# Kernel tuning notes

Measured on AMD Instinct MI355X. Metric: run time of the kernel, lower is better.

## Reference

```python
"""Hybrid bidirectional encoder trunk: DEPTH layers of parallel head groups (grouped-query attention with qk-RMSNorm and 2-D axial rotary | differential attention with partial rotary), dense SwiGLU FFN, adaLN shift/scale/gate conditioning, and a final conditioned RMSNorm.
The same parameter arrays are applied to two request groups.
Inputs: x_prompt (BATCH, SEQ, D_MODEL), x_sample (DEC_BATCH, DEC_SEQ, D_MODEL), c_prompt (BATCH, D_MODEL), c_sample (DEC_BATCH, D_MODEL); per-layer weights stacked on a leading DEPTH axis.
Outputs: (y_prompt (BATCH, SEQ, D_MODEL), y_sample (DEC_BATCH, DEC_SEQ, D_MODEL)).
"""
import math
import jax, jax.numpy as jnp
from jax import lax

D_MODEL = 1024
BATCH = 2
SEQ = 16384
DEPTH = 2
DEC_BATCH = 1
DEC_SEQ = 16384

HEAD_DIM = 64
A_HEADS = 8
A_KV_HEADS = 2
A_GROUP = A_HEADS // A_KV_HEADS
B_HEADS = 4
B_V_DIM = 2 * HEAD_DIM
A_WIDTH = A_HEADS * HEAD_DIM
B_WIDTH = B_HEADS * B_V_DIM
MIX_WIDTH = A_WIDTH + B_WIDTH
A_Q = A_HEADS * HEAD_DIM
A_KV = A_KV_HEADS * HEAD_DIM
B_QK = B_HEADS * 2 * HEAD_DIM
B_V = B_HEADS * B_V_DIM
IN_WIDTH = A_Q + 2 * A_KV + 2 * B_QK + B_V
SPLIT_POINTS = (A_Q, A_Q + A_KV, A_Q + 2 * A_KV, A_Q + 2 * A_KV + B_QK, A_Q + 2 * A_KV + 2 * B_QK)
D_FF = -(-8 * D_MODEL // (3 * 256)) * 256
GRID_W = 64
AXIAL_THETA = 10000.0
ROPE_THETA = 500000.0
PARTIAL_ROT = HEAD_DIM // 4
Q_BLOCK = 128
NORM_EPS = 1e-6


def rms_norm(x, g):
    xf = x.astype(jnp.float32)
    y = xf * lax.rsqrt(jnp.mean(xf * xf, axis=-1, keepdims=True) + NORM_EPS)
    return (y * g.astype(jnp.float32)).astype(x.dtype)


def rope_tables(pos, dim, theta):
    inv = 1.0 / (theta ** (jnp.arange(0, dim, 2, dtype=jnp.float32) / dim))
    ang = pos.astype(jnp.float32)[:, None] * inv[None, :]
    return (jnp.cos(ang), jnp.sin(ang))


def rotate(x, cos, sin):
    half = x.shape[-1] // 2
    xf = x.astype(jnp.float32)
    x1, x2 = xf[..., :half], xf[..., half:]
    c = cos[:, None, :]
    s = sin[:, None, :]
    return jnp.concatenate([x1 * c - x2 * s, x1 * s + x2 * c], axis=-1).astype(x.dtype)


def axial_rope(x, tabs):
    cos_r, sin_r, cos_c, sin_c = tabs
    half = HEAD_DIM // 2
    return jnp.concatenate([rotate(x[..., :half], cos_r, sin_r), rotate(x[..., half:], cos_c, sin_c)], axis=-1)


def partial_rope(x, cos, sin):
    return jnp.concatenate([rotate(x[..., :PARTIAL_ROT], cos, sin), x[..., PARTIAL_ROT:]], axis=-1)


def sweep_query_blocks(fn, qs):
    b, s = qs[0].shape[:2]
    nb = s // Q_BLOCK
    blocks = tuple(jnp.moveaxis(q.reshape((b, nb, Q_BLOCK) + q.shape[2:]), 1, 0) for q in qs)
    out = lax.map(fn, blocks)
    out = jnp.moveaxis(out, 0, 1)
    return out.reshape((b, s) + out.shape[3:])


def gqa_attention(q, k, v):
    scale = HEAD_DIM ** -0.5

    def block(qs):
        (qb,) = qs
        sc = jnp.einsum("bqkgd,bskd->bkgqs", qb, k).astype(jnp.float32) * scale
        p = jax.nn.softmax(sc, axis=-1).astype(v.dtype)
        return jnp.einsum("bkgqs,bskd->bqkgd", p, v)

    return sweep_query_blocks(block, (q,))


def diff_attention(q1, q2, k1, k2, v, lam):
    scale = HEAD_DIM ** -0.5

    def block(qs):
        q1b, q2b = qs
        s1 = jnp.einsum("bqhd,bshd->bhqs", q1b, k1).astype(jnp.float32) * scale
        s2 = jnp.einsum("bqhd,bshd->bhqs", q2b, k2).astype(jnp.float32) * scale
        p = (jax.nn.softmax(s1, axis=-1) - lam * jax.nn.softmax(s2, axis=-1)).astype(v.dtype)
        return jnp.einsum("bhqs,bshe->bqhe", p, v)

    return sweep_query_blocks(block, (q1, q2))


def encoder_layer(x, c_act, tabs_axial, tabs_partial, layer_idx, w_ada, b_ada, g_mix, w_in, g_q_a, g_k_a,
                  lam_q1, lam_k1, lam_q2, lam_k2, g_subln, w_out, g_ffn, w_gate_up, w_down):
    b, s, _ = x.shape
    mod = (c_act @ w_ada + b_ada)[:, None, :]
    sh1, sc1, gt1, sh2, sc2, gt2 = jnp.split(mod, 6, axis=-1)

    h = rms_norm(x, g_mix) * (1.0 + sc1) + sh1
    proj = h @ w_in
    qa, ka, va, qb, kb, vb = jnp.split(proj, SPLIT_POINTS, axis=-1)

    qa = axial_rope(rms_norm(qa.reshape(b, s, A_HEADS, HEAD_DIM), g_q_a), tabs_axial)
    qa = qa.reshape(b, s, A_KV_HEADS, A_GROUP, HEAD_DIM)
    ka = axial_rope(rms_norm(ka.reshape(b, s, A_KV_HEADS, HEAD_DIM), g_k_a), tabs_axial)
    va = va.reshape(b, s, A_KV_HEADS, HEAD_DIM)
    o_a = gqa_attention(qa, ka, va).reshape(b, s, A_WIDTH)

    cos_p, sin_p = tabs_partial
    qb = partial_rope(qb.reshape(b, s, B_HEADS * 2, HEAD_DIM), cos_p, sin_p).reshape(b, s, B_HEADS, 2, HEAD_DIM)
    kb = partial_rope(kb.reshape(b, s, B_HEADS * 2, HEAD_DIM), cos_p, sin_p).reshape(b, s, B_HEADS, 2, HEAD_DIM)
    vb = vb.reshape(b, s, B_HEADS, B_V_DIM)
    lam_init = 0.8 - 0.6 * math.exp(-0.3 * layer_idx)
    lam = (jnp.exp(jnp.sum(lam_q1.astype(jnp.float32) * lam_k1.astype(jnp.float32)))
           - jnp.exp(jnp.sum(lam_q2.astype(jnp.float32) * lam_k2.astype(jnp.float32))) + lam_init)
    o_b = diff_attention(qb[..., 0, :], qb[..., 1, :], kb[..., 0, :], kb[..., 1, :], vb, lam)
    o_b = (rms_norm(o_b, g_subln) * (1.0 - lam_init)).reshape(b, s, B_WIDTH)

    mixed = jnp.concatenate([o_a, o_b], axis=-1) @ w_out
    x = x + gt1 * mixed

    h = rms_norm(x, g_ffn) * (1.0 + sc2) + sh2
    gate, up = jnp.split(h @ w_gate_up, 2, axis=-1)
    x = x + gt2 * ((jax.nn.silu(gate) * up) @ w_down)
    return x


def run_trunk(x, c, w_ada, b_ada, g_mix, w_in, g_q_a, g_k_a, lam_q1, lam_k1, lam_q2, lam_k2, g_subln,
              w_out, g_ffn, w_gate_up, w_down, w_ada_final, b_ada_final, g_final):
    n = x.shape[1]
    rows = n // GRID_W
    row_idx = jnp.repeat(jnp.arange(rows), GRID_W)
    col_idx = jnp.tile(jnp.arange(GRID_W), rows)
    tabs_axial = rope_tables(row_idx, HEAD_DIM // 2, AXIAL_THETA) + rope_tables(col_idx, HEAD_DIM // 2, AXIAL_THETA)
    tabs_partial = rope_tables(jnp.arange(n), PARTIAL_ROT, ROPE_THETA)
    c_act = jax.nn.silu(c)
    for l in range(DEPTH):
        x = encoder_layer(x, c_act, tabs_axial, tabs_partial, l, w_ada[l], b_ada[l], g_mix[l], w_in[l],
                          g_q_a[l], g_k_a[l], lam_q1[l], lam_k1[l], lam_q2[l], lam_k2[l], g_subln[l],
                          w_out[l], g_ffn[l], w_gate_up[l], w_down[l])
    mod = (c_act @ w_ada_final + b_ada_final)[:, None, :]
    shift, scale = jnp.split(mod, 2, axis=-1)
    return rms_norm(x, g_final) * (1.0 + scale) + shift


def setup_inputs(seed: int = 0) -> dict:
    key = jax.random.key(seed)
    ks = jax.random.split(key, 24)
    f32 = jnp.float32
    nrm = lambda k, shape, s: jax.random.normal(k, shape, f32) * s
    return {
        "x_prompt": nrm(ks[0], (BATCH, SEQ, D_MODEL), 1.0),
        "x_sample": nrm(ks[1], (DEC_BATCH, DEC_SEQ, D_MODEL), 1.0),
        "c_prompt": nrm(ks[2], (BATCH, D_MODEL), 1.0),
        "c_sample": nrm(ks[3], (DEC_BATCH, D_MODEL), 1.0),
        "w_ada": nrm(ks[4], (DEPTH, D_MODEL, 6 * D_MODEL), 0.5 * D_MODEL ** -0.5),
        "b_ada": nrm(ks[5], (DEPTH, 6 * D_MODEL), 0.02),
        "g_mix": 1.0 + nrm(ks[6], (DEPTH, D_MODEL), 0.05),
        "w_in": nrm(ks[7], (DEPTH, D_MODEL, IN_WIDTH), D_MODEL ** -0.5),
        "g_q_a": 1.0 + nrm(ks[8], (DEPTH, HEAD_DIM), 0.05),
        "g_k_a": 1.0 + nrm(ks[9], (DEPTH, HEAD_DIM), 0.05),
        "lam_q1": nrm(ks[10], (DEPTH, HEAD_DIM), 0.1),
        "lam_k1": nrm(ks[11], (DEPTH, HEAD_DIM), 0.1),
        "lam_q2": nrm(ks[12], (DEPTH, HEAD_DIM), 0.1),
        "lam_k2": nrm(ks[13], (DEPTH, HEAD_DIM), 0.1),
        "g_subln": 1.0 + nrm(ks[14], (DEPTH, B_V_DIM), 0.05),
        "w_out": nrm(ks[15], (DEPTH, MIX_WIDTH, D_MODEL), MIX_WIDTH ** -0.5),
        "g_ffn": 1.0 + nrm(ks[16], (DEPTH, D_MODEL), 0.05),
        "w_gate_up": nrm(ks[17], (DEPTH, D_MODEL, 2 * D_FF), D_MODEL ** -0.5),
        "w_down": nrm(ks[18], (DEPTH, D_FF, D_MODEL), D_FF ** -0.5),
        "w_ada_final": nrm(ks[19], (D_MODEL, 2 * D_MODEL), 0.5 * D_MODEL ** -0.5),
        "b_ada_final": nrm(ks[20], (2 * D_MODEL,), 0.02),
        "g_final": 1.0 + nrm(ks[21], (D_MODEL,), 0.05),
    }


def reference(x_prompt, x_sample, c_prompt, c_sample, w_ada, b_ada, g_mix, w_in, g_q_a, g_k_a,
              lam_q1, lam_k1, lam_q2, lam_k2, g_subln, w_out, g_ffn, w_gate_up, w_down,
              w_ada_final, b_ada_final, g_final):
    y_prompt = run_trunk(x_prompt, c_prompt, w_ada, b_ada, g_mix, w_in, g_q_a, g_k_a, lam_q1, lam_k1,
                         lam_q2, lam_k2, g_subln, w_out, g_ffn, w_gate_up, w_down,
                         w_ada_final, b_ada_final, g_final)
    y_sample = run_trunk(x_sample, c_sample, w_ada, b_ada, g_mix, w_in, g_q_a, g_k_a, lam_q1, lam_k1,
                         lam_q2, lam_k2, g_subln, w_out, g_ffn, w_gate_up, w_down,
                         w_ada_final, b_ada_final, g_final)
    return (y_prompt, y_sample)
```

## Files before the change

kernel.hip:

```cpp
#include <hip/hip_runtime.h>
#include <hip/hip_cooperative_groups.h>
#include <cstdio>
#include <cstdint>
#include <cmath>
namespace cg = cooperative_groups;
namespace pg8 {
#define PG8_LAS __attribute__((address_space(3)))
typedef unsigned short bf16_t;
typedef short bf16x8 __attribute__((ext_vector_type(8)));
typedef float f32x4 __attribute__((ext_vector_type(4)));
typedef unsigned u32x4 __attribute__((ext_vector_type(4)));
constexpr int BM = 256, BK = 64, HALF = 128, HTB = HALF * BK * 2  , STAGE_BYTES = 8 * HTB, NXCD = 8, WGM = 8;

__host__ __device__ __forceinline__ int lds_byte(int r, int c) { const int st = (r >> 4) * 2 + (c >> 5), rr = r & 15, cc = c & 31, ob = rr * 64 + cc * 2; return st * 1024 + (ob ^ (((ob >> 9) & 1) << 5)); }
__host__ __device__ __forceinline__ void stage_rc(int b, int& R, int& C) { const int st = b / 1024, sb = b % 1024, swz = sb ^ (((sb >> 9) & 1) << 5); R = (st >> 1) * 16 + swz / 64; C = (st & 1) * 32 + (swz % 64) / 2; }
__host__ __device__ __forceinline__ int perm32(int rho) { const int n = rho >> 4, i = rho & 15; return 8 * (i >> 2) + 4 * n + (i & 3); }

struct Unit { int pm, pn; };
struct Gemm { const bf16_t* A; const bf16_t* Bt; int M, N, K; };

struct StaticOrder {
    int nM, nN, nwg, G, c;
    __host__ __device__ void init(int M, int N, int G_, int c_) { nM = M / BM; nN = N / BM; nwg = nM * nN; G = G_; c = c_; }
    __host__ __device__ bool next(int i, Unit& u) const {
// ... 680 lines not shown
    } else {
      float gs[8];
      #pragma unroll
      for(int j=0;j<8;++j)gs[j]=gsub[(lane&15)*8+j]*gscale;
      u32x4 a1[8];
      #pragma unroll
      for(int i=0;i<8;++i){const int row=i*4+(lane>>4),ch=lane&15; a1[i]=*(const u32x4*)(Ow+(long)row*PO+ch*8);}
      #pragma unroll
      for(int i=0;i<8;++i){const int row=i*4+(lane>>4),ch=lane&15; const u32x4 v=*(const u32x4*)(stg+row*128+ch*8);
        float x[8]; float ss=0.f;
        #pragma unroll
        for(int j=0;j<4;++j){ const float o1l=__builtin_bit_cast(float,a1[i][j]<<16),o1h=__builtin_bit_cast(float,a1[i][j]&0xffff0000u),o2l=__builtin_bit_cast(float,v[j]<<16),o2h=__builtin_bit_cast(float,v[j]&0xffff0000u);
          x[2*j]=o1l-lam*o2l; x[2*j+1]=o1h-lam*o2h; ss+=x[2*j]*x[2*j]+x[2*j+1]*x[2*j+1]; }
        ss+=dppx_<0xB1>(ss); ss+=dppx_<0x4E>(ss); ss+=dppx_<0x141>(ss); ss+=dppx_<0x140>(ss);
        const float rn=__builtin_amdgcn_rsqf(ss*(1.f/128.f)+1e-6f);
        u32x4 w;
        #pragma unroll
        for(int j=0;j<4;++j)w[j]=cvtpk_s(x[2*j]*rn*gs[2*j],x[2*j+1]*rn*gs[2*j+1]);
        ATTN_STORE16(Ow+(long)row*PO+ch*8,w);}
    } }
  asm volatile("s_waitcnt lgkmcnt(0)\n\ts_barrier":::"memory");
  #undef DMA_K
  #undef DMA_V
  #undef VSL
  #undef CMASK
  #undef START
  #undef RESC
  #undef ROT
}
constexpr int ATTN_LDS_BYTES=LDS_BYTES;
#undef SBAR
#undef WAIT_BAR
}
constexpr int DM = 1024, SEQL = 16384, NSEQ = 3, MROWS = NSEQ * SEQL;
constexpr int DEPTH = 2, INW = 2304, DFF = 2816, GU = 2 * DFF, ADA = 6 * DM;
constexpr float NORM_EPS = 1e-6f;
constexpr size_t MiB = 1u << 20;
constexpr size_t WS_TAB = 0;
constexpr size_t WS_TP = WS_TAB, WS_TR = WS_TAB + 1 * MiB, WS_TC = WS_TR + 32768;
constexpr size_t WS_MOD = 2 * MiB;
constexpr size_t WS_MODF = WS_MOD + (size_t)DEPTH * 3 * ADA * 4;
constexpr size_t WS_GUARD = 3 * MiB;
constexpr size_t WS_BAR = 3 * MiB + 65536;
constexpr size_t WS_SS = 3 * MiB + 131072;
constexpr size_t WS_SHW1 = 2 * MiB + 262144;
constexpr size_t WS_SHW2 = 2 * MiB + 393216;
constexpr size_t WS_W = 4 * MiB;
constexpr size_t W_IN_E = (size_t)INW * DM, W_OUT_E = (size_t)DM * DM, W_GU_E = (size_t)GU * DM, W_DN_E = (size_t)DM * DFF;
constexpr size_t W_LAYER_E = W_IN_E + W_OUT_E + W_GU_E + W_DN_E;
constexpr size_t WS_XN = 52 * MiB;
constexpr size_t WS_PROJ = 148 * MiB;
constexpr size_t WS_MIX = 364 * MiB;
constexpr size_t WS_HID = WS_PROJ;
constexpr size_t WS_END = 460 * MiB;
static_assert(WS_W + DEPTH * W_LAYER_E * 2 <= WS_XN, "weights fit");
static_assert(WS_HID + (size_t)MROWS * DFF * 2 <= WS_END, "hid fits");
constexpr int LDS_BYTES = 147456;

#define GAS __attribute__((address_space(1)))
#define LAS __attribute__((address_space(3)))
typedef unsigned short bf16;
typedef unsigned v4u __attribute__((ext_vector_type(4)));
typedef unsigned v2u __attribute__((ext_vector_type(2)));
typedef float f32x4 __attribute__((ext_vector_type(4)));
typedef float f32x2 __attribute__((ext_vector_type(2)));
#define LDS_WAIT() asm volatile("s_waitcnt lgkmcnt(0)" ::: "memory")
// ... 133 lines not shown
        float wf[16];
#pragma unroll
        for (int i = 0; i < 4; ++i) { wf[2 * i] = __builtin_bit_cast(float, w0[i] << 16); wf[2 * i + 1] = __builtin_bit_cast(float, w0[i] & 0xffff0000u);
            wf[8 + 2 * i] = __builtin_bit_cast(float, w1[i] << 16); wf[8 + 2 * i + 1] = __builtin_bit_cast(float, w1[i] & 0xffff0000u); }
#pragma unroll
        for (int b = 0; b < 3; ++b) { const f32x4* sp = (const f32x4*)(sh + (size_t)b * ADA) + 4 * F.lane; float a = 0.f;
#pragma unroll
            for (int i = 0; i < 4; ++i) { const f32x4 sv = sp[i]; a += (sv.x * wf[4 * i] + sv.y * wf[4 * i + 1]) + (sv.z * wf[4 * i + 2] + sv.w * wf[4 * i + 3]); }
            a = wave_sum(a, F.lane); if (F.lane == 0) dst[(size_t)b * dstride] = a; }
    }
}
__device__ __forceinline__ void e_final(const Frame& F, float* out, const float* g, const float* modf) {
    for (int m0 = F.gw; m0 < MROWS; m0 += F.NGW * RB) {
        f32x4 v[RB][4];
#pragma unroll
        for (int r = 0; r < RB; ++r) { const int m = m0 + r * F.NGW; if (m < MROWS) { const f32x4* xr = (const f32x4*)(out + (size_t)m * DM) + F.lane;
#pragma unroll
            for (int j = 0; j < 4; ++j) v[r][j] = xr[64 * j]; } }
#pragma unroll
        for (int r = 0; r < RB; ++r) { const int m = m0 + r * F.NGW; if (m < MROWS) { const int b = m >> 14; float s2 = 0.f;
#pragma unroll
            for (int j = 0; j < 4; ++j) s2 += (v[r][j].x * v[r][j].x + v[r][j].y * v[r][j].y) + (v[r][j].z * v[r][j].z + v[r][j].w * v[r][j].w);
            const float rstd = __builtin_amdgcn_rsqf(wave_sum(s2, F.lane) * (1.f / DM) + NORM_EPS);
            f32x4* xr = (f32x4*)(out + (size_t)m * DM) + F.lane;
            const f32x4* gp = (const f32x4*)g + F.lane; const f32x4* shp = (const f32x4*)(modf + b * 2 * DM) + F.lane; const f32x4* scp = (const f32x4*)(modf + b * 2 * DM + DM) + F.lane;
#pragma unroll
            for (int j = 0; j < 4; ++j) xr[64 * j] = v[r][j] * rstd * gp[64 * j] * (1.0f + scp[64 * j]) + shp[64 * j]; } }
    }
}
__device__ __forceinline__ void unpk8(v4u w, float* f) {
#pragma unroll
    for (int i = 0; i < 4; ++i) { f[2 * i] = __builtin_bit_cast(float, w[i] << 16); f[2 * i + 1] = __builtin_bit_cast(float, w[i] & 0xffff0000u); } }
__device__ __forceinline__ v4u pk8(const float* f) { v4u w; w.x = pk2(f[0], f[1]); w.y = pk2(f[2], f[3]); w.z = pk2(f[4], f[5]); w.w = pk2(f[6], f[7]); return w; }
__device__ __forceinline__ void e_qk_fix(const Frame& F, bf16* PROJ, const float* gq, const float* gk, const f32x2* TP, const f32x2* TR, const f32x2* TC, float C2, unsigned* guard) {
    float mq2 = 0.f, mk2 = 0.f;
    const int d = F.lane, l7 = d & 7;
    float g_q[8], g_k[8];
#pragma unroll
    for (int j = 0; j < 8; ++j) { g_q[j] = gq[8 * l7 + j]; g_k[j] = gk[8 * l7 + j]; }
    const bool second = (d & 2) != 0;
    const bool bsec = (d & 1) != 0;
    const bool brot = l7 < 2;
    int m = F.gw;
    v4u qa = {0, 0, 0, 0}, ka = {0, 0, 0, 0}, qb = {0, 0, 0, 0}, kb = {0, 0, 0, 0};
    if (m < MROWS) { const bf16* pr = PROJ + (size_t)m * INW; qa = *((const v4u*)pr + d); if (d < 16) ka = *((const v4u*)(pr + 512) + d); qb = *((const v4u*)(pr + 768) + d); kb = *((const v4u*)(pr + 1280) + d); }
    while (m < MROWS) {
        const int mn = m + F.NGW;
        v4u nqa = {0, 0, 0, 0}, nka = {0, 0, 0, 0}, nqb = {0, 0, 0, 0}, nkb = {0, 0, 0, 0};
        if (mn < MROWS) { const bf16* pn = PROJ + (size_t)mn * INW; nqa = *((const v4u*)pn + d); if (d < 16) nka = *((const v4u*)(pn + 512) + d); nqb = *((const v4u*)(pn + 768) + d); nkb = *((const v4u*)(pn + 1280) + d); }
        bf16* pr = PROJ + (size_t)m * INW; const int t = m & (SEQL - 1);
        f32x2 ca[8], cp[8];
        { const f32x2* tb = (l7 < 4) ? TR + (t >> 6) * 16 + 8 * (d & 1) : TC + (t & 63) * 16 + 8 * (d & 1);
#pragma unroll
          for (int j = 0; j < 8; ++j) ca[j] = tb[j];
#pragma unroll
          for (int j = 0; j < 8; ++j) cp[j] = TP[t * 8 + j]; }
        float q[8], k[8], y[8];
        unpk8(qa, q); unpk8(ka, k);
        { float ss = 0.f;
#pragma unroll
          for (int j = 0; j < 8; ++j) ss += q[j] * q[j];
          ss = sum8(ss);
          const float rn = __builtin_amdgcn_rsqf(ss * (1.f / 64.f) + NORM_EPS);
#pragma unroll
          for (int j = 0; j < 8; ++j) y[j] = q[j] * rn * g_q[j];
#pragma unroll
          for (int j = 0; j < 8; ++j) { const float p = dppx<0x4E>(y[j]); q[j] = (second ? (p * ca[j].y + y[j] * ca[j].x) : (y[j] * ca[j].x - p * ca[j].y)) * C2; }
          *((v4u*)pr + d) = pk8(q); }
        { float ss = 0.f;
#pragma unroll
          for (int j = 0; j < 8; ++j) ss += k[j] * k[j];
          ss = sum8(ss);
          const float rn = __builtin_amdgcn_rsqf(ss * (1.f / 64.f) + NORM_EPS);
#pragma unroll
          for (int j = 0; j < 8; ++j) y[j] = k[j] * rn * g_k[j];
#pragma unroll
          for (int j = 0; j < 8; ++j) { const float p = dppx<0x4E>(y[j]); k[j] = second ? (p * ca[j].y + y[j] * ca[j].x) : (y[j] * ca[j].x - p * ca[j].y); }
          if (d < 16) *((v4u*)(pr + 512) + d) = pk8(k); }
        { unpk8(qb, q); unpk8(kb, k);
          float sq = 0.f, sk = 0.f;
#pragma unroll
          for (int j = 0; j < 8; ++j) { sq += q[j] * q[j]; sk += k[j] * k[j]; }
          sq = sum8(sq); sk = sum8(sk);
          mq2 = fmaxf(mq2, sq); mk2 = fmaxf(mk2, sk);
#pragma unroll
          for (int j = 0; j < 8; ++j) { const float pq = dppx<0xB1>(q[j]), pk = dppx<0xB1>(k[j]);
              y[j] = bsec ? (pq * cp[j].y + q[j] * cp[j].x) : (q[j] * cp[j].x - pq * cp[j].y);
              k[j] = bsec ? (pk * cp[j].y + k[j] * cp[j].x) : (k[j] * cp[j].x - pk * cp[j].y); }
          if (brot) { *((v4u*)(pr + 768) + d) = pk8(y); *((v4u*)(pr + 1280) + d) = pk8(k); } }
        m = mn; qa = nqa; ka = nka; qb = nqb; kb = nkb;
    }
#pragma unroll
    for (int o = 1; o < 64; o <<= 1) { mq2 = fmaxf(mq2, shx(mq2, d, o)); mk2 = fmaxf(mk2, shx(mk2, d, o)); }
    LAS float* red = (LAS float*)(F.lds);
    __syncthreads();
    if (F.lane == 0) { red[F.wave * 2] = mq2; red[F.wave * 2 + 1] = mk2; }
    __syncthreads();
    if (F.tid < 2) { float mm = 0.f;
#pragma unroll
        for (int w = 0; w < 8; ++w) mm = fmaxf(mm, red[w * 2 + F.tid]);
        atomicMax(guard + F.tid, __builtin_bit_cast(unsigned, mm)); }
    __syncthreads();
}
__device__ __forceinline__ void e_diff_combine(const Frame& F, bf16* MIX, const bf16* O2, const float* lq1, const float* lk1, const float* lq2, const float* lk2, const float* gsub, float lam_init) {
    const float lam = __expf(wave_sum(lq1[F.lane] * lk1[F.lane], F.lane)) - __expf(wave_sum(lq2[F.lane] * lk2[F.lane], F.lane)) + lam_init;
    float gs[8];
#pragma unroll
    for (int j = 0; j < 8; ++j) gs[j] = gsub[8 * (F.lane & 15) + j] * (1.0f - lam_init);
    for (int m0 = F.gw; m0 < MROWS; m0 += F.NGW * RB) {
        v4u a[RB], b[RB];
#pragma unroll
// ... 50 lines not shown
}

__device__ __forceinline__ void xcd_barrier(const XcdBarrier& b) {
    asm volatile("s_waitcnt vmcnt(0)" ::: "memory");
    __syncthreads();
    if (threadIdx.x == 0) {
        unsigned* bar = b.bar;
        unsigned bx = b.x; asm volatile("" : "+s"(bx));
        __builtin_amdgcn_s_waitcnt(0);
        unsigned nloc = b.st[0], nx = b.st[1];
        if (nloc == 0u) { xcd_barrier_complete(bar, bx, nloc, nx); b.st[0] = nloc; b.st[1] = nx; }
        const unsigned old = xb_add(&bar[XB_XSUB(bx)], 1u);
        const unsigned gen = old / nloc;
        if (old + 1u == (gen + 1u) * nloc) {
            __builtin_amdgcn_fence(__ATOMIC_RELEASE, "agent");
            asm volatile("s_waitcnt vmcnt(0)" ::: "memory");
            const unsigned og = xb_add(&bar[XB_TOP], 1u);
            const unsigned tg = og / nx;
            if (og + 1u == (tg + 1u) * nx) xb_add(&bar[XB_TOPGEN], 1u);
            else XB_SPIN(xb_ld(&bar[XB_TOPGEN]) == tg, bar);
            __builtin_amdgcn_fence(__ATOMIC_ACQUIRE, "agent");
            xb_add(&bar[XB_XGEN(bx)], 1u);
            asm volatile("s_waitcnt vmcnt(0)" ::: "memory");
        } else {
            XB_SPIN(xb_ld(&bar[XB_XGEN(bx)]) == gen, bar);
            __builtin_amdgcn_fence(__ATOMIC_ACQUIRE, "agent");
            asm volatile("s_waitcnt vmcnt(0)" ::: "memory");
        }
    }
    __syncthreads();
}
constexpr float ATT_C2 = 0.125f * 1.4426950408889634f;
constexpr int ATT_UNITS = NSEQ * 8 * 64;
template <bool FA, bool FB> __device__ __forceinline__ void attn_phase_all(const Frame& F, char* lds, const bf16* PROJ, bf16* MIX, float lam, const float* gsub, float gscale) {
    const int G = F.G, bx = blockIdx.x;
    const bool xs = (G % 8 == 0) && (ATT_UNITS % 8 == 0);
    const int cx = xs ? G / 8 : G, per = xs ? ATT_UNITS / 8 : ATT_UNITS, ubase = xs ? (bx % 8) * per : 0, j = xs ? bx / 8 : bx;
    for (int q = j; q < per; q += cx) {
        const int u = ubase + q; const int qb = u & 63, bh = u >> 6, b = bh >> 3, hd = bh & 7;
        const attn_body::bf16* P = (const attn_body::bf16*)PROJ + (size_t)b * SEQL * INW;
        attn_body::attn_unit<8, FA>(qb, P + 64 * hd, P + 512 + 64 * (hd >> 2), P + 640 + 64 * (hd >> 2), (attn_body::bf16*)(MIX + (size_t)b * SEQL * DM + 64 * hd), DM, lds);
    }
    const int per2 = per / 2, ubase2 = xs ? (bx % 8) * per2 : 0;
    for (int q = j; q < per2; q += cx) {
        const int u = ubase2 + q; const int qb = u & 63, bh = u >> 6, b = bh >> 2, h = bh & 3;
        const attn_bfat::bf16* P = (const attn_bfat::bf16*)PROJ + (size_t)b * SEQL * INW;
        bf16* Ob = MIX + (size_t)b * SEQL * DM + 512 + 128 * h;
#pragma unroll 1
        for (int s = 0; s < 2; ++s)
            attn_bfat::attn_unit<8, FB>(qb, P + 768 + 128 * h + 64 * s, P + 1280 + 128 * h + 64 * s, P + 1792 + 128 * h, (attn_bfat::bf16*)Ob, DM, lds, s == 1, lam, gsub, gscale);
    }
}

__global__ void __launch_bounds__(512, 2) mk_fwd(Args args) {
    extern __shared__ __attribute__((aligned(16))) unsigned char lds[];
    cg::grid_group grid = cg::this_grid();
    volatile LAS unsigned* bst = (volatile LAS unsigned*)((LAS unsigned char*)lds + (LDS_BYTES - 64));
    if (threadIdx.x < 2) bst[threadIdx.x] = 0u;
    __syncthreads();
    const XcdBarrier xbar = xcd_barrier_post((unsigned*)(args.ws + WS_BAR), bst);
#define GSYNC() xcd_barrier(xbar)
    Frame F;
    F.lds = (LAS unsigned char*)lds; F.tid = threadIdx.x; F.lane = F.tid & 63; F.wave = __builtin_amdgcn_readfirstlane(F.tid >> 6);
    F.G = gridDim.x; F.gw = blockIdx.x * 8 + F.wave; F.NGW = F.G * 8;
    unsigned char* ws = args.ws;
    const float* xp = args.in[0]; const float* xsm = args.in[1]; float* out = args.out;
    bf16* XN = (bf16*)(ws + WS_XN); bf16* O2 = (bf16*)(ws + WS_XN); bf16* PROJ = (bf16*)(ws + WS_PROJ); bf16* MIX = (bf16*)(ws + WS_MIX); bf16* HID = (bf16*)(ws + WS_HID);
    const float* MOD = (const float*)(ws + WS_MOD); const float* MODF = (const float*)(ws + WS_MODF);
    const f32x2* TP = (const f32x2*)(ws + WS_TP); const f32x2* TR = (const f32x2*)(ws + WS_TR); const f32x2* TC = (const f32x2*)(ws + WS_TC);

#define REFRESH() do { int t_ = threadIdx.x; asm volatile("" : "+v"(t_)); F.tid = t_; F.lane = t_ & 63; F.wave = __builtin_amdgcn_readfirstlane(t_ >> 6); F.gw = blockIdx.x * 8 + F.wave; } while (0)
    p0_prologue(F, args);
    grid.sync();
    float* SS = (float*)(ws + WS_SS);
    REFRESH(); e_scale_ss(F, xp, xsm, args.in[6], MOD, DM, XN, SS);
    e_shift_gemv(F, ws);
    GSYNC();
#pragma unroll 1
    for (int l = 0; l < DEPTH; ++l) {
        const float* x0 = l == 0 ? xp : out; const float* x1 = l == 0 ? xsm : out + (size_t)2 * SEQL * DM;
        const float* modl = MOD + (size_t)l * 3 * ADA;
        const bf16* wl = (const bf16*)(ws + WS_W) + (size_t)l * W_LAYER_E;
        { pg8::Gemm g{XN, wl, MROWS, INW, DM}; pg8::StaticOrder S; S.init(MROWS, INW, F.G, (int)blockIdx.x);
          pg8::EpiProj E{PROJ, INW, 3, 5, ATT_C2, SS + (size_t)(2 * l) * MROWS, (const float*)(ws + WS_SHW1) + (size_t)l * 3 * INW, INW};
          pg8::gemm_phase<pg8::EpiProj, pg8::StaticOrder, true, true>(F.lds, g, S, E); }
        GSYNC();
        REFRESH(); e_qk_fix(F, PROJ, args.in[8] + l * 64, args.in[9] + l * 64, TP, TR, TC, ATT_C2, (unsigned*)(ws + WS_GUARD) + 2 * l);
        GSYNC();
        {
          int t_ = threadIdx.x; asm volatile("" : "+v"(t_));
          float ga = fabsf(args.in[8][l * 64 + (t_ & 63)]), gb = fabsf(args.in[9][l * 64 + (t_ & 63)]);
#pragma unroll
          for (int o = 1; o < 64; o <<= 1) { ga = fmaxf(ga, shx(ga, t_ & 63, o)); gb = fmaxf(gb, shx(gb, t_ & 63, o)); }
          const bool fa = __builtin_amdgcn_readfirstlane((int)(64.5f * ga * gb * ATT_C2 <= 48.f)) != 0;
          const unsigned* gw_ = (const unsigned*)(ws + WS_GUARD) + 2 * l;
          const float q2 = __builtin_bit_cast(float, __hip_atomic_load(gw_, __ATOMIC_RELAXED, __HIP_MEMORY_SCOPE_AGENT)), k2 = __builtin_bit_cast(float, __hip_atomic_load(gw_ + 1, __ATOMIC_RELAXED, __HIP_MEMORY_SCOPE_AGENT));
          const bool fb = __builtin_amdgcn_readfirstlane((int)(q2 * k2 <= 48.f * 48.f)) != 0;
          const float lam_ = __expf(wave_sum(args.in[10][l * 64 + (t_ & 63)] * args.in[11][l * 64 + (t_ & 63)], t_ & 63)) - __expf(wave_sum(args.in[12][l * 64 + (t_ & 63)] * args.in[13][l * 64 + (t_ & 63)], t_ & 63)) + args.lam_init[l];
          if (fa && fb) attn_phase_all<true, true>(F, (char*)lds, PROJ, MIX, lam_, args.in[14] + l * 128, 1.0f - args.lam_init[l]);
          else if (fa) attn_phase_all<true, false>(F, (char*)lds, PROJ, MIX, lam_, args.in[14] + l * 128, 1.0f - args.lam_init[l]);
          else if (fb) attn_phase_all<false, true>(F, (char*)lds, PROJ, MIX, lam_, args.in[14] + l * 128, 1.0f - args.lam_init[l]);
          else attn_phase_all<false, false>(F, (char*)lds, PROJ, MIX, lam_, args.in[14] + l * 128, 1.0f - args.lam_init[l]); }
        GSYNC();
        { pg8::Gemm g{MIX, wl + W_IN_E, MROWS, DM, DM}; pg8::StaticOrder S; S.init(MROWS, DM, F.G, (int)blockIdx.x);
          pg8::EpiResGateNorm E{x0, x1, out, modl + 2 * DM, ADA, XN, args.in[16] + l * DM, modl + 4 * DM, SS + (size_t)(2 * l + 1) * MROWS};
          pg8::gemm_phase<pg8::EpiResGateNorm, pg8::StaticOrder, true, true>(F.lds, g, S, E); }
        GSYNC();
        { pg8::Gemm g{XN, wl + W_IN_E + W_OUT_E, MROWS, GU, DM}; pg8::StaticOrder S; S.init(MROWS, GU, F.G, (int)blockIdx.x);
          pg8::EpiSwiGLU E{HID, DFF, SS + (size_t)(2 * l + 1) * MROWS, (const float*)(ws + WS_SHW2) + (size_t)l * 3 * GU, GU};
          pg8::gemm_phase<pg8::EpiSwiGLU, pg8::StaticOrder, true, true>(F.lds, g, S, E); }
        GSYNC();
        { pg8::Gemm g{HID, wl + W_IN_E + W_OUT_E + W_GU_E, MROWS, DM, DFF}; pg8::StaticOrder S; S.init(MROWS, DM, F.G, (int)blockIdx.x);
          if (l + 1 < DEPTH) { pg8::EpiResGateNorm E{out, out + (size_t)2 * SEQL * DM, out, modl + 5 * DM, ADA, XN, args.in[6] + (l + 1) * DM, modl + 3 * ADA + DM, SS + (size_t)(2 * l + 2) * MROWS};
              pg8::gemm_phase<pg8::EpiResGateNorm, pg8::StaticOrder, true, true>(F.lds, g, S, E); }
          else { pg8::EpiResGate E{out, out + (size_t)2 * SEQL * DM, out, modl + 5 * DM, ADA};
              pg8::gemm_phase<pg8::EpiResGate, pg8::StaticOrder, true, true>(F.lds, g, S, E); } }
        GSYNC();
    }
    REFRESH(); e_final(F, out, args.in[21], MODF);
}

extern "C" void kernel_launch(void* const* d_in, const int* in_sizes, int n_in, void* d_out, int out_size, void* d_ws, size_t ws_size, hipStream_t stream) {
    static int grid = 0;
    if (grid == 0) {
        if (n_in != 22 || out_size != MROWS * DM || ws_size < WS_END) { fprintf(stderr, "kernel_launch: unexpected shapes (n_in %d, out %d, ws %zu)\n", n_in, out_size, ws_size); grid = -1; return; }
        int dev = 0, cus = 0, per_cu = 0;
        if (hipGetDevice(&dev) != hipSuccess || hipDeviceGetAttribute(&cus, hipDeviceAttributeMultiprocessorCount, dev) != hipSuccess) { grid = -1; return; }
        if (hipFuncSetAttribute((const void*)mk_fwd, hipFuncAttributeMaxDynamicSharedMemorySize, LDS_BYTES) != hipSuccess) { fprintf(stderr, "kernel_launch: hipFuncSetAttribute failed\n"); grid = -1; return; }
        if (hipOccupancyMaxActiveBlocksPerMultiprocessor(&per_cu, (const void*)mk_fwd, 512, LDS_BYTES) != hipSuccess || per_cu < 1) { fprintf(stderr, "kernel_launch: occupancy query says %d\n", per_cu); per_cu = 1; }
        (void)hipGetLastError();
        grid = cus * per_cu;
    }
    if (grid < 0) return;
    if (hipMemsetAsync((char*)d_ws + WS_BAR, 0, 16384, stream) != hipSuccess) { fprintf(stderr, "kernel_launch: memset failed\n"); return; }
    Args a{};
// ... 10 lines not shown
```

Baseline: 10.52 ms.

## Compute GQA attention QK^T in FP8 using pre-quantized K buffer

```diff
diff --git a/kernel.hip b/kernel.hip
--- a/kernel.hip
+++ b/kernel.hip
@@ -736,6 +736,165 @@
 #undef SBAR
 #undef WAIT_BAR
 }
+namespace attn_a8 {
+using namespace attn_body;
+#define SBAR() __builtin_amdgcn_sched_barrier(0)
+#define WAIT_BAR(N) asm volatile("s_waitcnt vmcnt(" #N ") lgkmcnt(0)\n\ts_barrier":::"memory")
+typedef int v8i_t __attribute__((ext_vector_type(8)));
+typedef __attribute__((address_space(3))) const u32x4* lds_q16;
+__device__ __forceinline__ f32x16 mf8(u32x4 klo,u32x4 khi,v8i_t q8,f32x16 c){ const v8i_t a={(int)klo[0],(int)klo[1],(int)klo[2],(int)klo[3],(int)khi[0],(int)khi[1],(int)khi[2],(int)khi[3]};
+  return __builtin_amdgcn_mfma_scale_f32_32x32x64_f8f6f4(a,q8,c,0,0,0,0x7F7F7F7F,0,0x7B7B7B7B); }
+template<int THRL,bool FIXED> __device__ __forceinline__ void attn_unit(int qb,const bf16*Qp,const unsigned char*__restrict__ K8h,const bf16*__restrict__ Vh,bf16*Op,int PO,char*shm){
+  int tid_=threadIdx.x; asm volatile("":"+v"(tid_)); const int tid=tid_,lane=tid&63,r32=lane&31,hi=lane>>5; const int wid=__builtin_amdgcn_readfirstlane(tid>>6);
+  const int q0=qb*QB;
+  const bf16*Qw=Qp+(long)(q0+wid*QBLK)*PQ;
+  const unsigned lds0=(unsigned)(uintptr_t)shm;
+  float*wsf=(float*)(shm+LDS_WS)+wid*64;
+  const unsigned char*ksrc=K8h+(long)lane*128+(wid&3)*16;
+  const bf16*vsrc=Vh+(long)(16*(wid&3)+(lane>>2))*PQ+(wid>>2)*32+(lane&3)*8;
+  const unsigned kdst=lds0+LDS_K+(wid&3)*1024, vdst=lds0+LDS_V+wid*1024;
+  #define DMA_K(t,slot) glds16(ksrc+(long)(t)*KVBLK*128,(unsigned)__builtin_amdgcn_readfirstlane(kdst+(slot)))
+  #define VSL(t) ((((t))&3)*VSLOTB)
+  #define DMA_V(t,slot) glds16(vsrc+(long)(t)*KVBLK*PQ,(unsigned)__builtin_amdgcn_readfirstlane(vdst+(slot)))
+  const int vb0=(int)(lds0+LDS_V)+((lane>>4)&1)*32+(lane&3)*8+(4*hi+((lane&15)>>2))*64;
+  u32x4 klo[2],khi_[2];
+  const lds_cptr shm3=(lds_cptr)shm; const lds_cptr kp0=shm3+LDS_K+hi*2048+r32*16; const lds_cptr vp0=shm3+LDS_V+((lane>>4)&1)*32+(lane&3)*8+(4*hi+((lane&15)>>2))*64;
+  constexpr int NT=SEQ/KVBLK;
+  DMA_K(0,0);DMA_V(0,VSL(0));DMA_K(1,SLOTB);DMA_V(1,VSL(1));
+  v8i_t q8;
+  { bf16x8 qv[4];
+    #pragma unroll
+    for(int c=0;c<4;++c)qv[c]=*reinterpret_cast<const bf16x8*>(&Qw[(long)r32*PQ+32*hi+8*c]);
+    #pragma unroll
+    for(int c=0;c<4;++c){ float f[8];
+      #pragma unroll
+      for(int e=0;e<8;++e)f[e]=__builtin_bit_cast(float,((unsigned)(unsigned short)qv[c][e])<<16)*16.0f;
+      int w0=__builtin_amdgcn_cvt_pk_fp8_f32(f[0],f[1],0,false); w0=__builtin_amdgcn_cvt_pk_fp8_f32(f[2],f[3],w0,true);
+      int w1=__builtin_amdgcn_cvt_pk_fp8_f32(f[4],f[5],0,false); w1=__builtin_amdgcn_cvt_pk_fp8_f32(f[6],f[7],w1,true);
+      q8[2*c]=w0; q8[2*c+1]=w1; } }
+  float mhat=0.f,l_reg=0.f;f32x16 o[2];o[0]=f32x16{};o[1]=f32x16{};f32x16 negm=f32x16{};asm volatile("":"+v"(negm));
+  #define CMASK(P0,P1,t) do{}while(0)
+  bool resc=false;
+  #define START(P0,P1) do{ const float rm=rowmax(P0,P1); resc=false; \
+    { const float dl=rm; mhat=fadd_s(mhat,dl); \
+      _Pragma("unroll") for(int r=0;r<16;++r){P0[r]=fsub_s(P0[r],dl);P1[r]=fsub_s(P1[r],dl);} \
+      _Pragma("unroll") for(int r=0;r<16;++r)negm[r]=-mhat; asm volatile("":"+v"(negm)); } \
+    _Pragma("unroll") for(int r=0;r<16;++r)P0[r]=__builtin_amdgcn_exp2f(P0[r]); }while(0)
+  #define RESC() do{ if(resc){ asm volatile("s_waitcnt lgkmcnt(0)":::"memory"); \
+      _Pragma("unroll") for(int d_=0;d_<2;++d_) _Pragma("unroll") for(int r=0;r<16;++r)o[d_][r]*=wsf[crow(r,hi)]; } }while(0)
+  f32x16 pA0,pA1,pB0,pB1;
+  int sl_prev=0,sl_cur=0,sl_next=SLOTB;
+  #define ROT() do{sl_prev=sl_cur;sl_cur=sl_next;sl_next=(sl_next==(NSLOT-1)*SLOTB)?0:sl_next+SLOTB;}while(0)
+  DMA_K(2,2*SLOTB);
+  WAIT_BAR(3);
+  { const u32x4 a0=*(lds_q16)(kp0),a1=*(lds_q16)(kp0+1024),b0=*(lds_q16)(kp0+512),b1=*(lds_q16)(kp0+1536); pA0=mf8(a0,a1,q8,negm); pA1=mf8(b0,b1,q8,negm); }asm volatile("s_nop 15\n\ts_nop 7":"+v"(pA0),"+v"(pA1));CMASK(pA0,pA1,0);
+  START(pA0,pA1);
+  _Pragma("unroll") for(int r=0;r<16;++r)pA1[r]=__builtin_amdgcn_exp2f(pA1[r]);
+  WAIT_BAR(0);
+  DMA_K(3,0);DMA_V(2,VSL(2));
+  ROT();
+  klo[0]=*(lds_q16)(kp0+sl_cur); khi_[0]=*(lds_q16)(kp0+sl_cur+1024); klo[1]=*(lds_q16)(kp0+sl_cur+512); khi_[1]=*(lds_q16)(kp0+sl_cur+1536);
+  WAIT_BAR(2);
+  s16x4 vlo[8],vhi[8]; u32x4 pw0,pw1,pw2,pw3;
+  #define PKW(P,B) cvtpk_s(P[B],P[B+1])
+  #define PAF(k) __builtin_bit_cast(bf16x8,pw##k)
+  #define VFR(i) (bf16x8){vlo[i][0],vlo[i][1],vlo[i][2],vlo[i][3],vhi[i][0],vhi[i][1],vhi[i][2],vhi[i][3]}
+  #define PIN(x) asm volatile("":"+v"(x))
+  #define MX3(a,b,c) __builtin_fmaxf(__builtin_fmaxf((a),(b)),(c))
+  #define GAPA(MF,A0,A1,A2,A3,W0,W1,PW) do{ MF; sacc+=A0; sacc+=A1; sacc+=A2; sacc+=A3; PIN(sacc); W0; W1; PIN(PW); SBAR(); }while(0)
+  #define EX(v) __builtin_amdgcn_exp2f(v)
+  #define GAPB(MF,X,B) do{ MF; X[B]=EX(X[B]); X[B+1]=EX(X[B+1]); X[B+2]=EX(X[B+2]); X[B+3]=EX(X[B+3]); PIN(X); SBAR(); }while(0)
+  #define VRD(i) do{ vlo[i]=vtr(vp_+(((i)>>2)*4096+((i)&3)*1024)); vhi[i]=vtr(vp_+(((i)>>2)*4096+((i)&3)*1024+512)); }while(0)
+  #define KRD(G,j) do{ if(G){ if((j)==0)klo[0]=*(lds_q16)(kp0+sl_next); else if((j)==1)khi_[0]=*(lds_q16)(kp0+sl_next+1024); else if((j)==2)klo[1]=*(lds_q16)(kp0+sl_next+512); else khi_[1]=*(lds_q16)(kp0+sl_next+1536); SBAR(); } }while(0)
+  #define STEP(C0,C1,P0,P1,t,GK,GV,GL) do{ SBAR(); \
+    const lds_cptr vp_=vp0+VSL((t)-1); \
+    VRD(0); SBAR(); float sacc=(P0[0]+P0[1]); \
+    GAPA(C0=mf8(klo[0],khi_[0],q8,negm), P0[2],P0[3],P0[4],P0[5],     pw0[0]=PKW(P0,0), pw0[1]=PKW(P0,2), pw0); \
+    VRD(4); SBAR(); GAPA(C1=mf8(klo[1],khi_[1],q8,negm), P0[6],P0[7],P0[8],P0[9],     pw0[2]=PKW(P0,4), pw0[3]=PKW(P0,6), pw0); \
+    VRD(1); SBAR(); GAPA((void)0,   P0[10],P0[11],P0[12],P0[13], pw1[0]=PKW(P0,8), pw1[1]=PKW(P0,10), pw1); \
+    VRD(5); SBAR(); GAPA((void)0,   P0[14],P0[15],P1[0],P1[1],   pw1[2]=PKW(P0,12),pw1[3]=PKW(P0,14), pw1); \
+    VRD(2); SBAR(); GAPA((void)0,   P1[2],P1[3],P1[4],P1[5],     pw2[0]=PKW(P1,0), pw2[1]=PKW(P1,2), pw2); \
+    VRD(6); SBAR(); GAPA((void)0,   P1[6],P1[7],P1[8],P1[9],     pw2[2]=PKW(P1,4), pw2[3]=PKW(P1,6), pw2); \
+    VRD(3); SBAR(); GAPA((void)0,   P1[10],P1[11],P1[12],P1[13], pw3[0]=PKW(P1,8), pw3[1]=PKW(P1,10), pw3); \
+    VRD(7); SBAR(); GAPA((void)0,   P1[14],P1[15],0.f,0.f,       pw3[2]=PKW(P1,12),pw3[3]=PKW(P1,14), pw3); \
+    l_reg+=sacc; \
+    if(GK){DMA_K((t)+3,sl_cur);} if(GV){DMA_V((t)+2,VSL((t)+2));} \
+    CMASK(C0,C1,t); \
+    if constexpr(!FIXED){ float a=MX3(C0[0],C0[1],C1[0]),b=MX3(C0[2],C0[3],C1[1]); a=MX3(a,C1[2],C1[3]); \
+      _Pragma("unroll") for(int r=4;r<16;r+=4){a=MX3(a,C0[r],C0[r+1]);b=MX3(b,C0[r+2],C0[r+3]);a=MX3(a,C1[r],C1[r+1]);b=MX3(b,C1[r+2],C1[r+3]);} \
+      float rm=__builtin_fmaxf(a,b); { auto rr=__builtin_amdgcn_permlane32_swap(__float_as_uint(rm),__float_as_uint(rm),false,false); rm=__builtin_fmaxf(__uint_as_float(rr[0]),__uint_as_float(rr[1])); } \
+      resc=false; \
+      if(__builtin_expect(__any(rm>(float)THRL),0)){ const float dl=__builtin_fmaxf(rm,0.f); mhat+=dl; \
+        _Pragma("unroll") for(int r=0;r<16;++r){C0[r]-=dl;C1[r]-=dl;} \
+        _Pragma("unroll") for(int r=0;r<16;++r)negm[r]=-mhat; asm volatile("":"+v"(negm)); \
+        const float f=__builtin_amdgcn_exp2f(-dl); l_reg*=f; if(hi==0)wsf[r32]=f; resc=true; } } \
+    SBAR(); \
+    GAPB(o[0]=__builtin_amdgcn_mfma_f32_32x32x16_bf16(PAF(0),VFR(0),o[0],0,0,0), C0,0); \
+    GAPB(o[1]=__builtin_amdgcn_mfma_f32_32x32x16_bf16(PAF(0),VFR(4),o[1],0,0,0), C0,4); \
+    KRD(GL,0); GAPB(o[0]=__builtin_amdgcn_mfma_f32_32x32x16_bf16(PAF(1),VFR(1),o[0],0,0,0), C0,8); \
+    KRD(GL,1); GAPB(o[1]=__builtin_amdgcn_mfma_f32_32x32x16_bf16(PAF(1),VFR(5),o[1],0,0,0), C0,12); \
+    KRD(GL,2); GAPB(o[0]=__builtin_amdgcn_mfma_f32_32x32x16_bf16(PAF(2),VFR(2),o[0],0,0,0), C1,0); \
+    KRD(GL,3); GAPB(o[1]=__builtin_amdgcn_mfma_f32_32x32x16_bf16(PAF(2),VFR(6),o[1],0,0,0), C1,4); \
+    GAPB(o[0]=__builtin_amdgcn_mfma_f32_32x32x16_bf16(PAF(3),VFR(3),o[0],0,0,0), C1,8); \
+    GAPB(o[1]=__builtin_amdgcn_mfma_f32_32x32x16_bf16(PAF(3),VFR(7),o[1],0,0,0), C1,12); \
+    }while(0)
+  int t=1;
+  #undef CMASK
+  #define CMASK(P0,P1,t) do{}while(0)
+  for(;t+5<NT;t+=2){
+    STEP(pB0,pB1,pA0,pA1,t,true,true,true);     WAIT_BAR(3); RESC(); ROT();
+    STEP(pA0,pA1,pB0,pB1,t+1,true,true,true);   WAIT_BAR(3); RESC(); ROT();
+  }
+  #undef CMASK
+  #define CMASK(P0,P1,t) do{}while(0)
+  #define ENDW(tt) do{ if((tt)+3<NT){WAIT_BAR(3);} else if((tt)+2<NT){WAIT_BAR(2);} else {WAIT_BAR(0);} }while(0)
+  for(;t+1<NT;t+=2){
+    STEP(pB0,pB1,pA0,pA1,t,(t+3<NT),(t+2<NT),(t+1<NT));       ENDW(t);   RESC(); ROT();
+    STEP(pA0,pA1,pB0,pB1,t+1,(t+4<NT),(t+3<NT),(t+2<NT));     ENDW(t+1); RESC(); ROT();
+  }
+  STEP(pB0,pB1,pA0,pA1,NT-1,false,false,false); RESC();
+  { float sacc=pB0[0]+pB0[1]; _Pragma("unroll") for(int r=2;r<16;++r)sacc+=pB0[r]; _Pragma("unroll") for(int r=0;r<16;++r)sacc+=pB1[r]; l_reg+=sacc;
+    pw0=(u32x4){PKW(pB0,0),PKW(pB0,2),PKW(pB0,4),PKW(pB0,6)};pw1=(u32x4){PKW(pB0,8),PKW(pB0,10),PKW(pB0,12),PKW(pB0,14)};pw2=(u32x4){PKW(pB1,0),PKW(pB1,2),PKW(pB1,4),PKW(pB1,6)};pw3=(u32x4){PKW(pB1,8),PKW(pB1,10),PKW(pB1,12),PKW(pB1,14)};
+    SBAR(); pv(o,vb0+VSL(NT-1),PAF(0),PAF(1),PAF(2),PAF(3)); }
+  #undef PKW
+  #undef PAF
+  #undef VFR
+  #undef PIN
+  #undef MX3
+  #undef GAPA
+  #undef GAPB
+  #undef EX
+  #undef VRD
+  #undef KRD
+  #undef STEP
+  #undef ENDW
+  {auto rr=__builtin_amdgcn_permlane32_swap(__float_as_uint(l_reg),__float_as_uint(l_reg),false,false);l_reg=__uint_as_float(rr[0])+__uint_as_float(rr[1]);}
+  if(hi==0)wsf[32+r32]=l_reg;asm volatile("s_waitcnt lgkmcnt(0)":::"memory");
+  float rli[16];
+  #pragma unroll
+  for(int r=0;r<16;++r)rli[r]=__builtin_amdgcn_rcpf(wsf[32+crow(r,hi)]);
+  bf16*Ow=Op+(long)(q0+wid*QBLK)*PO;
+  { bf16*stg=(bf16*)(shm+LDS_OST)+wid*2048;
+    #pragma unroll
+    for(int r=0;r<16;++r){const int orow=crow(r,hi);
+      #pragma unroll
+      for(int d0=0;d0<2;++d0)stg[orow*64+d0*32+r32]=__float2bfloat16(o[d0][r]*rli[r]);}
+    asm volatile("s_waitcnt lgkmcnt(0)":::"memory");
+    #pragma unroll
+    for(int i=0;i<4;++i){const int row=i*8+(lane>>3),ch=lane&7; const u32x4 v=*(const u32x4*)(stg+row*64+ch*8); ATTN_STORE16(Ow+(long)row*PO+ch*8,v);} }
+  asm volatile("s_waitcnt lgkmcnt(0)\n\ts_barrier":::"memory");
+  #undef DMA_K
+  #undef DMA_V
+  #undef VSL
+  #undef CMASK
+  #undef START
+  #undef RESC
+  #undef ROT
+}
+constexpr int ATTN_LDS_BYTES=LDS_BYTES;
+#undef SBAR
+#undef WAIT_BAR
+}
 constexpr int DM = 1024, SEQL = 16384, NSEQ = 3, MROWS = NSEQ * SEQL;
 constexpr int DEPTH = 2, INW = 2304, DFF = 2816, GU = 2 * DFF, ADA = 6 * DM;
 constexpr float NORM_EPS = 1e-6f;
@@ -935,7 +1094,7 @@
 #pragma unroll
     for (int i = 0; i < 4; ++i) { f[2 * i] = __builtin_bit_cast(float, w[i] << 16); f[2 * i + 1] = __builtin_bit_cast(float, w[i] & 0xffff0000u); } }
 __device__ __forceinline__ v4u pk8(const float* f) { v4u w; w.x = pk2(f[0], f[1]); w.y = pk2(f[2], f[3]); w.z = pk2(f[4], f[5]); w.w = pk2(f[6], f[7]); return w; }
-__device__ __forceinline__ void e_qk_fix(const Frame& F, bf16* PROJ, const float* gq, const float* gk, const f32x2* TP, const f32x2* TR, const f32x2* TC, float C2, unsigned* guard) {
+__device__ __forceinline__ void e_qk_fix(const Frame& F, bf16* PROJ, const float* gq, const float* gk, const f32x2* TP, const f32x2* TR, const f32x2* TC, float C2, unsigned* guard, unsigned char* K8) {
     float mq2 = 0.f, mk2 = 0.f;
     const int d = F.lane, l7 = d & 7;
     float g_q[8], g_k[8];
@@ -979,7 +1138,10 @@
           for (int j = 0; j < 8; ++j) y[j] = k[j] * rn * g_k[j];
 #pragma unroll
           for (int j = 0; j < 8; ++j) { const float p = dppx<0x4E>(y[j]); k[j] = second ? (p * ca[j].y + y[j] * ca[j].x) : (y[j] * ca[j].x - p * ca[j].y); }
-          if (d < 16) *((v4u*)(pr + 512) + d) = pk8(k); }
+          if (d < 16) { *((v4u*)(pr + 512) + d) = pk8(k);
+              int w0 = __builtin_amdgcn_cvt_pk_fp8_f32(k[0], k[1], 0, false); w0 = __builtin_amdgcn_cvt_pk_fp8_f32(k[2], k[3], w0, true);
+              int w1 = __builtin_amdgcn_cvt_pk_fp8_f32(k[4], k[5], 0, false); w1 = __builtin_amdgcn_cvt_pk_fp8_f32(k[6], k[7], w1, true);
+              *((v2u*)(K8 + (size_t)m * 128) + d) = (v2u){(unsigned)w0, (unsigned)w1}; } }
         { unpk8(qb, q); unpk8(kb, k);
           float sq = 0.f, sk = 0.f;
 #pragma unroll
@@ -1096,14 +1258,15 @@
 }
 constexpr float ATT_C2 = 0.125f * 1.4426950408889634f;
 constexpr int ATT_UNITS = NSEQ * 8 * 64;
-template <bool FA, bool FB> __device__ __forceinline__ void attn_phase_all(const Frame& F, char* lds, const bf16* PROJ, bf16* MIX, float lam, const float* gsub, float gscale) {
+template <bool FA, bool FB> __device__ __forceinline__ void attn_phase_all(const Frame& F, char* lds, const bf16* PROJ, bf16* MIX, float lam, const float* gsub, float gscale, const unsigned char* K8) {
     const int G = F.G, bx = blockIdx.x;
     const bool xs = (G % 8 == 0) && (ATT_UNITS % 8 == 0);
     const int cx = xs ? G / 8 : G, per = xs ? ATT_UNITS / 8 : ATT_UNITS, ubase = xs ? (bx % 8) * per : 0, j = xs ? bx / 8 : bx;
     for (int q = j; q < per; q += cx) {
         const int u = ubase + q; const int qb = u & 63, bh = u >> 6, b = bh >> 3, hd = bh & 7;
         const attn_body::bf16* P = (const attn_body::bf16*)PROJ + (size_t)b * SEQL * INW;
-        attn_body::attn_unit<8, FA>(qb, P + 64 * hd, P + 512 + 64 * (hd >> 2), P + 640 + 64 * (hd >> 2), (attn_body::bf16*)(MIX + (size_t)b * SEQL * DM + 64 * hd), DM, lds);
+        if constexpr (FA) attn_a8::attn_unit<8, true>(qb, P + 64 * hd, K8 + (size_t)b * SEQL * 128 + 64 * (hd >> 2), P + 640 + 64 * (hd >> 2), (attn_body::bf16*)(MIX + (size_t)b * SEQL * DM + 64 * hd), DM, lds);
+        else attn_body::attn_unit<8, false>(qb, P + 64 * hd, P + 512 + 64 * (hd >> 2), P + 640 + 64 * (hd >> 2), (attn_body::bf16*)(MIX + (size_t)b * SEQL * DM + 64 * hd), DM, lds);
     }
     const int per2 = per / 2, ubase2 = xs ? (bx % 8) * per2 : 0;
     for (int q = j; q < per2; q += cx) {
@@ -1149,7 +1312,7 @@
           pg8::EpiProj E{PROJ, INW, 3, 5, ATT_C2, SS + (size_t)(2 * l) * MROWS, (const float*)(ws + WS_SHW1) + (size_t)l * 3 * INW, INW};
           pg8::gemm_phase<pg8::EpiProj, pg8::StaticOrder, true, true>(F.lds, g, S, E); }
         GSYNC();
-        REFRESH(); e_qk_fix(F, PROJ, args.in[8] + l * 64, args.in[9] + l * 64, TP, TR, TC, ATT_C2, (unsigned*)(ws + WS_GUARD) + 2 * l);
+        REFRESH(); e_qk_fix(F, PROJ, args.in[8] + l * 64, args.in[9] + l * 64, TP, TR, TC, ATT_C2, (unsigned*)(ws + WS_GUARD) + 2 * l, ws + WS_XN);
         GSYNC();
         {
           int t_ = threadIdx.x; asm volatile("" : "+v"(t_));
@@ -1161,10 +1324,10 @@
           const float q2 = __builtin_bit_cast(float, __hip_atomic_load(gw_, __ATOMIC_RELAXED, __HIP_MEMORY_SCOPE_AGENT)), k2 = __builtin_bit_cast(float, __hip_atomic_load(gw_ + 1, __ATOMIC_RELAXED, __HIP_MEMORY_SCOPE_AGENT));
           const bool fb = __builtin_amdgcn_readfirstlane((int)(q2 * k2 <= 48.f * 48.f)) != 0;
           const float lam_ = __expf(wave_sum(args.in[10][l * 64 + (t_ & 63)] * args.in[11][l * 64 + (t_ & 63)], t_ & 63)) - __expf(wave_sum(args.in[12][l * 64 + (t_ & 63)] * args.in[13][l * 64 + (t_ & 63)], t_ & 63)) + args.lam_init[l];
-          if (fa && fb) attn_phase_all<true, true>(F, (char*)lds, PROJ, MIX, lam_, args.in[14] + l * 128, 1.0f - args.lam_init[l]);
-          else if (fa) attn_phase_all<true, false>(F, (char*)lds, PROJ, MIX, lam_, args.in[14] + l * 128, 1.0f - args.lam_init[l]);
-          else if (fb) attn_phase_all<false, true>(F, (char*)lds, PROJ, MIX, lam_, args.in[14] + l * 128, 1.0f - args.lam_init[l]);
-          else attn_phase_all<false, false>(F, (char*)lds, PROJ, MIX, lam_, args.in[14] + l * 128, 1.0f - args.lam_init[l]); }
+          if (fa && fb) attn_phase_all<true, true>(F, (char*)lds, PROJ, MIX, lam_, args.in[14] + l * 128, 1.0f - args.lam_init[l], (const unsigned char*)(ws + WS_XN));
+          else if (fa) attn_phase_all<true, false>(F, (char*)lds, PROJ, MIX, lam_, args.in[14] + l * 128, 1.0f - args.lam_init[l], (const unsigned char*)(ws + WS_XN));
+          else if (fb) attn_phase_all<false, true>(F, (char*)lds, PROJ, MIX, lam_, args.in[14] + l * 128, 1.0f - args.lam_init[l], (const unsigned char*)(ws + WS_XN));
+          else attn_phase_all<false, false>(F, (char*)lds, PROJ, MIX, lam_, args.in[14] + l * 128, 1.0f - args.lam_init[l], (const unsigned char*)(ws + WS_XN)); }
         GSYNC();
         { pg8::Gemm g{MIX, wl + W_IN_E, MROWS, DM, DM}; pg8::StaticOrder S; S.init(MROWS, DM, F.G, (int)blockIdx.x);
           pg8::EpiResGateNorm E{x0, x1, out, modl + 2 * DM, ADA, XN, args.in[16] + l * DM, modl + 4 * DM, SS + (size_t)(2 * l + 1) * MROWS};
```

New measurement: 10.08 ms. -4.2%, faster.
